# Optimization experiments

Measured on AMD Instinct MI355X. Metric: run time of the kernel, lower is better.

Reference implementation:

```python
import math
import jax, jax.numpy as jnp
from jax import lax


D_MODEL = 1024
BATCH = 4
SEQ = 8192
DEPTH = 4

N_MIXERS = 2
N_A = (DEPTH + 1) // 2
N_B = DEPTH // 2
A_HEADS = 16
A_QK_DIM = 64
A_V_DIM = 64
A_KV_RANK = 256
IDX_HEADS = 8
IDX_DIM = 64
TOPK_MAX = 256
A_SPLITS = [A_HEADS * A_QK_DIM,
            A_HEADS * A_QK_DIM + A_KV_RANK,
            A_HEADS * A_QK_DIM + A_KV_RANK + IDX_HEADS * IDX_DIM,
            A_HEADS * A_QK_DIM + A_KV_RANK + IDX_HEADS * IDX_DIM + IDX_DIM]
A_IN = A_SPLITS[-1] + IDX_HEADS
B_HEADS = 8
B_HEAD_DIM = 64
B_QK = 2 * B_HEADS * B_HEAD_DIM
B_IN = 3 * B_QK
REL_BUCKETS = 32
REL_MAX_DIST = 128
BIAS_HEADS = A_HEADS
D_FF = 4 * D_MODEL
Q_BLOCK = 128
LN_EPS = 1e-5
NEG = -1e30
DN_ALPHA = (2 * DEPTH) ** 0.25
DN_BETA = (8 * DEPTH) ** -0.25


def _layer_norm(x, g, b):
    xf = x.astype(jnp.float32)
    mu = jnp.mean(xf, -1, keepdims=True)
    var = jnp.mean(jnp.square(xf - mu), -1, keepdims=True)
    return ((xf - mu) * lax.rsqrt(var + LN_EPS)).astype(x.dtype) * g + b


def _rms_norm(x, g):
    xf = x.astype(jnp.float32)
    return (xf * lax.rsqrt(jnp.mean(xf * xf, -1, keepdims=True) + LN_EPS)).astype(x.dtype) * g


def _rel_bucket(dist):
    n = jnp.maximum(dist, 0)
    max_exact = REL_BUCKETS // 2
    nf = jnp.maximum(n, 1).astype(jnp.float32)
    large = max_exact + (jnp.log(nf / max_exact) / math.log(REL_MAX_DIST / max_exact)
                         * (REL_BUCKETS - max_exact)).astype(jnp.int32)
    large = jnp.minimum(large, REL_BUCKETS - 1)
    return jnp.where(n < max_exact, n, large)


def _to_blocks(a):
    B, S = a.shape[:2]
    return jnp.moveaxis(a.reshape(B, S // Q_BLOCK, Q_BLOCK, *a.shape[2:]), 1, 0)


def _from_blocks(a):
    nb, B, Q = a.shape[:3]
    return jnp.moveaxis(a, 0, 1).reshape(B, nb * Q, *a.shape[3:])


def _dsa_mixer(h, w_in, kv_norm, w_uk, w_uv, w_o, rel_bias):
    B, S, _ = h.shape
    topk = min(TOPK_MAX, S // 4)
    proj = h @ w_in
    q, ckv, iq, ik, iw = jnp.split(proj, A_SPLITS, axis=-1)
    q = q.reshape(B, S, A_HEADS, A_QK_DIM)
    ckv = _rms_norm(ckv, kv_norm)
    iq = iq.reshape(B, S, IDX_HEADS, IDX_DIM)
    iw = iw * (IDX_HEADS ** -0.5 * IDX_DIM ** -0.5)
    pos = jnp.arange(S, dtype=jnp.int32)

    def block(args):
        qb, iqb, iwb, tpos = args
        idx_logits = jnp.einsum('bqhd,bsd->bhqs', iqb, ik).astype(jnp.float32)
        score = jnp.einsum('bhqs,bqh->bqs', jax.nn.relu(idx_logits), iwb.astype(jnp.float32))
        causal = pos[None, :] <= tpos[:, None]
        score = jnp.where(causal[None], score, -jnp.inf)
        _, sel = lax.top_k(score, topk)
        valid = sel <= tpos[None, :, None]
        kv_sel = jax.vmap(lambda cb, ib: cb[ib])(ckv, sel)
        q_lat = jnp.einsum('bqhd,hdr->bqhr', qb, w_uk) * (A_QK_DIM ** -0.5)
        logits = jnp.einsum('bqhr,bqkr->bhqk', q_lat, kv_sel).astype(jnp.float32)
        bias = rel_bias[_rel_bucket(tpos[None, :, None] - sel)]
        logits = logits + jnp.transpose(bias, (0, 3, 1, 2))
        logits = jnp.where(valid[:, None], logits, NEG)
        p = jax.nn.softmax(logits, axis=-1).astype(h.dtype)
        o_lat = jnp.einsum('bhqk,bqkr->bqhr', p, kv_sel)
        return jnp.einsum('bqhr,hrd->bqhd', o_lat, w_uv)

    o = lax.map(block, (_to_blocks(q), _to_blocks(iq), _to_blocks(iw),
                        pos.reshape(S // Q_BLOCK, Q_BLOCK)))
    o = _from_blocks(o)
    return o.reshape(B, S, A_HEADS * A_V_DIM) @ w_o


def _diff_mixer(h, w_in, lam, subln_g, w_o, rel_bias, layer_idx):
    B, S, _ = h.shape
    lam_init = 0.8 - 0.6 * math.exp(-0.3 * layer_idx)
    proj = h @ w_in
    q, k, v = jnp.split(proj, 3, axis=-1)
    q = q.reshape(B, S, B_HEADS, 2, B_HEAD_DIM) * (B_HEAD_DIM ** -0.5)
    k = k.reshape(B, S, B_HEADS, 2, B_HEAD_DIM)
    v = v.reshape(B, S, B_HEADS, 2 * B_HEAD_DIM)
    lam_f = lam.astype(jnp.float32)
    lam_full = (jnp.exp(jnp.sum(lam_f[0] * lam_f[1])) - jnp.exp(jnp.sum(lam_f[2] * lam_f[3]))
                + lam_init)
    pos = jnp.arange(S, dtype=jnp.int32)

    def block(args):
        qb, tpos = args
        logits = jnp.einsum('bqhmd,bshmd->bhmqs', qb, k).astype(jnp.float32)
        bias = rel_bias[_rel_bucket(tpos[:, None] - pos[None, :])]
        bias = jnp.transpose(bias.reshape(Q_BLOCK, S, B_HEADS, 2), (2, 3, 0, 1))
        causal = pos[None, :] <= tpos[:, None]
        logits = jnp.where(causal, logits + bias, NEG)
        p = jax.nn.softmax(logits, axis=-1)
        a = p[:, :, 0] - lam_full * p[:, :, 1]
        return jnp.einsum('bhqs,bshe->bqhe', a.astype(h.dtype), v)

    o = _from_blocks(lax.map(block, (_to_blocks(q), pos.reshape(S // Q_BLOCK, Q_BLOCK))))
    o = _rms_norm(o, subln_g) * (1.0 - lam_init)
    return o.reshape(B, S, B_HEADS * 2 * B_HEAD_DIM) @ w_o


def _sqrelu_mlp(h, w1, w2):
    return jnp.square(jax.nn.relu(h @ w1)) @ w2


def setup_inputs(seed: int = 0) -> dict:
    key = jax.random.key(seed)
    ks = jax.random.split(key, 20)
    nrm = lambda k, shape, s: jax.random.normal(k, shape, jnp.float32) * s
    D = D_MODEL
    b_w_in = nrm(ks[10], (N_B, D, B_IN), D ** -0.5)
    b_w_in = b_w_in.at[..., 2 * B_QK:].multiply(DN_BETA)
    return {
        'x': nrm(ks[0], (BATCH, SEQ, D), 1.0),
        'c': nrm(ks[1], (BATCH, D), 1.0),
        'rel_bias': nrm(ks[2], (REL_BUCKETS, BIAS_HEADS), 0.5),
        'ada_w': nrm(ks[3], (DEPTH, D, 6 * D), 0.1 * D ** -0.5),
        'ada_b': nrm(ks[4], (DEPTH, 6 * D), 0.01),
        'ln_g': 1.0 + nrm(ks[5], (DEPTH, 2, D), 0.02),
        'ln_b': nrm(ks[6], (DEPTH, 2, D), 0.02),
        'a_w_in': nrm(ks[7], (N_A, D, A_IN), D ** -0.5),
        'a_kv_norm': 1.0 + nrm(ks[8], (N_A, A_KV_RANK), 0.02),
        'a_w_uk': nrm(ks[9], (N_A, A_HEADS, A_QK_DIM, A_KV_RANK), A_KV_RANK ** -0.5),
        'a_w_uv': nrm(ks[11], (N_A, A_HEADS, A_KV_RANK, A_V_DIM), DN_BETA * A_KV_RANK ** -0.5),
        'a_w_o': nrm(ks[12], (N_A, A_HEADS * A_V_DIM, D), DN_BETA * (A_HEADS * A_V_DIM) ** -0.5),
        'b_w_in': b_w_in,
        'b_lambda': nrm(ks[13], (N_B, 4, B_HEAD_DIM), 0.1),
        'b_subln': 1.0 + nrm(ks[14], (N_B, 2 * B_HEAD_DIM), 0.02),
        'b_w_o': nrm(ks[15], (N_B, B_QK, D), DN_BETA * B_QK ** -0.5),
        'mlp_w1': nrm(ks[16], (DEPTH, D, D_FF), D ** -0.5),
        'mlp_w2': nrm(ks[17], (DEPTH, D_FF, D), DN_BETA * D_FF ** -0.5),
    }


def reference(x, c, rel_bias, ada_w, ada_b, ln_g, ln_b,
              a_w_in, a_kv_norm, a_w_uk, a_w_uv, a_w_o,
              b_w_in, b_lambda, b_subln, b_w_o,
              mlp_w1, mlp_w2):
    mod = jnp.einsum('bd,lde->lbe', jax.nn.silu(c), ada_w) + ada_b[:, None]
    for i in range(DEPTH):
        sh_t, sc_t, g_t, sh_c, sc_c, g_c = [m[:, None] for m in jnp.split(mod[i], 6, axis=-1)]
        h = x * (1.0 + sc_t) + sh_t
        j = i // N_MIXERS
        if i % N_MIXERS == 0:
            y = _dsa_mixer(h, a_w_in[j], a_kv_norm[j], a_w_uk[j], a_w_uv[j], a_w_o[j], rel_bias)
        else:
            y = _diff_mixer(h, b_w_in[j], b_lambda[j], b_subln[j], b_w_o[j], rel_bias, i)
        x = _layer_norm(DN_ALPHA * x + (1.0 + g_t) * y, ln_g[i, 0], ln_b[i, 0])
        h = x * (1.0 + sc_c) + sh_c
        y = _sqrelu_mlp(h, mlp_w1[i], mlp_w2[i])
        x = _layer_norm(DN_ALPHA * x + (1.0 + g_c) * y, ln_g[i, 1], ln_b[i, 1])
    return x
```

## Files before the change

kernel.hip:

```cpp
#include <hip/hip_runtime.h>
#include <hip/hip_cooperative_groups.h>
#include <stdint.h>
#include <stdio.h>
namespace cg = cooperative_groups;

typedef unsigned short u16;
typedef short bf16x8 __attribute__((ext_vector_type(8)));
typedef short s16x4 __attribute__((ext_vector_type(4)));
typedef float f32x16 __attribute__((ext_vector_type(16)));
typedef float f32x4 __attribute__((ext_vector_type(4)));
typedef float f32x2 __attribute__((ext_vector_type(2)));
typedef __bf16 bf16x2_t __attribute__((ext_vector_type(2)));
typedef unsigned u32x4 __attribute__((ext_vector_type(4)));
typedef unsigned u32x2 __attribute__((ext_vector_type(2)));
typedef __attribute__((address_space(3))) s16x4* lds_s16x4_ptr;

#define DI __device__ __forceinline__
#ifndef PROBE_DUP
#define PROBE_DUP 0
#endif

constexpr int D = 1024, NBATCH = 4, S = 8192, T = NBATCH * S;
constexpr int A_INP = 1920;
constexpr float DN_ALPHA = 1.6817928305074292f;
// ... 498 lines not shown
    float wq[2][8];
#pragma unroll
    for (int qq = 0; qq < 2; qq++) {
      const float* wp = iw + (tb + tw + 2 * u + qq) * 8;
      f32x4 w0 = *(const f32x4*)wp, w1 = *(const f32x4*)(wp + 4);
#pragma unroll
      for (int h = 0; h < 4; h++) {
        wq[qq][h] = w0[h];
        wq[qq][4 + h] = w1[h];
      }
    }
    float thr[2] = {-INFINITY, -INFINITY};
    __builtin_amdgcn_wave_barrier();
    if (lane < 4) cnt[lane] = 0;
    __builtin_amdgcn_wave_barrier();
    const int nkb = (tw + 3) / 32 + 1;
    const u16* kp = ik + tb * 64 + lane * 8;
    bf16x8 ring[4][4];
#pragma unroll
    for (int i = 0; i < 4; i++) {
      const int kbn = (i < nkb) ? i : nkb - 1;
#pragma unroll
      for (int ks = 0; ks < 4; ks++) ring[i][ks] = *(const bf16x8*)(kp + (size_t)(kbn * 4 + ks) * 512);
    }
#pragma unroll 1
    for (int kb0 = 0; kb0 < nkb; kb0 += 4) {
#pragma unroll
      for (int i = 0; i < 4; i++) {
        const int kb = kb0 + i;
        {
          f32x16 acc;
#pragma unroll
          for (int r = 0; r < 16; r++) acc[r] = 0.f;
#pragma unroll
          for (int ks = 0; ks < 4; ks++) acc = mfma32(aq[ks], ring[i][ks], acc);
          {
            const int kbn = (kb + 4 < nkb) ? kb + 4 : nkb - 1;
#pragma unroll
            for (int ks = 0; ks < 4; ks++) ring[i][ks] = *(const bf16x8*)(kp + (size_t)(kbn * 4 + ks) * 512);
          }
          const int key = kb * 32 + l31;
#pragma unroll
          for (int qq = 0; qq < 2; qq++) {
            float s0 = 0.f, s1 = 0.f;
#pragma unroll
            for (int h = 0; h < 8; h += 2) {
              s0 = fmaf(wq[qq][h], relu_i(acc[8 * qq + h]), s0);
              s1 = fmaf(wq[qq][h + 1], relu_i(acc[8 * qq + h + 1]), s1);
            }
            float s = s0 + s1;
            s += 0.0f;
            const int tq = tw + 2 * u + qq;
            if (key <= tq && s >= thr[qq]) {
              const int qs = 2 * u + qq;
              const int pos = atomicAdd(&cnt[qs], 1);
              vals[qs * CAP + pos] = s;
              idxs[qs * CAP + pos] = (u16)key;
            }
          }
        }
      }
      __builtin_amdgcn_wave_barrier();
      const int c0 = cnt[0], c1 = cnt[1], c2 = cnt[2], c3 = cnt[3];
      if (c0 > CAP - 128 || c1 > CAP - 128 || c2 > CAP - 128 || c3 > CAP - 128) {
        float to[4] = {0.f, 0.f, 0.f, 0.f};
        compact4<false>(vals, idxs, cnt, lane, to);
        __builtin_amdgcn_wave_barrier();
        const int d0 = cnt[0], d1 = cnt[1], d2 = cnt[2], d3 = cnt[3];
        if (d0 > CAP - 256 || d1 > CAP - 256 || d2 > CAP - 256 || d3 > CAP - 256) {
          compact4<true>(vals, idxs, cnt, lane, to);
          __builtin_amdgcn_wave_barrier();
        }
        if (c0 > TOPK && u == 0) thr[0] = to[0];
        if (c1 > TOPK && u == 0) thr[1] = to[1];
        if (c2 > TOPK && u == 1) thr[0] = to[2];
        if (c3 > TOPK && u == 1) thr[1] = to[3];
      }
    }
    {
      const int c0 = cnt[0], c1 = cnt[1], c2 = cnt[2], c3 = cnt[3];
      if (c0 > TOPK || c1 > TOPK || c2 > TOPK || c3 > TOPK) {
        float to[4];
        compact4<true>(vals, idxs, cnt, lane, to);
        __builtin_amdgcn_wave_barrier();
      }
    }
#pragma unroll 1
    for (int qs = 0; qs < 4; qs++) {
      const int n = cnt[qs];
      u16* sp = sel + (tb + tw + qs) * 256;
#pragma unroll
      for (int j = 0; j < 4; j++) {
        const int e = j * 64 + lane;
        sp[e] = (e < n) ? idxs[qs * CAP + e] : (u16)0xffffu;
      }
    }
  }
}

DI void sparse_phase(const u16* __restrict__ q, const u16* __restrict__ ckvn, const u16* __restrict__ sel,
                     const u16* __restrict__ wuk, const u16* __restrict__ wuv, const float* __restrict__ rel_bias,
                     u16* scratch, u16* __restrict__ o, char* smem, int bid, int nb) {
  constexpr int GS = 264;
  const int tid = opq_tid(), lane = tid & 63, w = __builtin_amdgcn_readfirstlane(tid >> 6), l15 = lane & 15, g = lane >> 4;
  u16* G = (u16*)smem + (size_t)w * 32 * GS;
  int* lut = (int*)(smem + 4 * 32 * GS * 2);
  float* rb = (float*)(lut + 128);
  __syncthreads();
  if (tid < 128) lut[tid] = rel_bucket(tid);
  for (int i = tid; i < 512; i += 256) rb[i] = rel_bias[i] * LOG2E;
  __syncthreads();
  u16* ql = scratch + (size_t)bid * (16 * 16 * 256);
  const int nitems = NBATCH * (S / 16);
  for (int it = bid; it < nitems; it += nb) {
    const int b = it & 3, qg = it >> 2;
    const int t0 = qg * 16;
    const size_t tb = (size_t)b * S;
    for (int hh = 0; hh < 4; hh++) {
      const int h = 4 * w + hh;
      bf16x8 bq[2];
#pragma unroll
      for (int ks = 0; ks < 2; ks++) bq[ks] = *(const bf16x8*)(q + (tb + t0 + l15) * 1024 + h * 64 + ks * 32 + g * 8);
#pragma unroll 4
      for (int rt = 0; rt < 16; rt++) {
        f32x4 acc = {0.f, 0.f, 0.f, 0.f};
#pragma unroll
        for (int ks = 0; ks < 2; ks++) {
          bf16x8 a = *(const bf16x8*)(wuk + ((size_t)h * 256 + rt * 16 + l15) * 64 + ks * 32 + g * 8);
          acc = mfma16(a, bq[ks], acc);
        }
        u32x2 ov;
        ov[0] = pk2(acc[0] * (0.125f * LOG2E), acc[1] * (0.125f * LOG2E));
        ov[1] = pk2(acc[2] * (0.125f * LOG2E), acc[3] * (0.125f * LOG2E));
        *(u32x2*)(ql + ((size_t)l15 * 16 + h) * 256 + rt * 16 + 4 * g) = ov;
      }
    }
    __syncthreads();
    {
      const u16* selw = sel + (tb + t0 + 4 * w) * 256;
      const int l31 = lane & 31;
      const int q4 = l15 >> 2, p4 = l15 & 3;
      const u16* ckb = ckvn + tb * 256;
      int idx_c = selw[l31];
      int idx_n = selw[32 + l31];
      u32x4 gr[16];
#pragma unroll
      for (int i = 0; i < 16; i++) {
        int id = __shfl(idx_c, (lane >> 5) + 2 * i);
        id = (id == 0xffff) ? 0 : id;
        gr[i] = *(const u32x4*)(ckb + (unsigned)(id * 256 + l31 * 8));
      }
      bf16x8 qb[8];
      float m_run = NEGF, l_run = 0.f;
      f32x4 O[16];
#pragma unroll 1
      for (int st = 0; st < 32; st++) {
        const int qi = st >> 3, ch = st & 7;
        const int qloc = 4 * w + qi;
        const int t = t0 + qloc;
        if (ch == 0) {
#pragma unroll
          for (int ks = 0; ks < 8; ks++) qb[ks] = *(const bf16x8*)(ql + ((size_t)qloc * 16 + l15) * 256 + ks * 32 + g * 8);
          m_run = NEGF;
          l_run = 0.f;
#pragma unroll
          for (int rt = 0; rt < 16; rt++) O[rt] = (f32x4){0.f, 0.f, 0.f, 0.f};
        }
#pragma unroll
        for (int i = 0; i < 16; i++) *(u32x4*)&G[((lane >> 5) + 2 * i) * GS + l31 * 8] = gr[i];
        __builtin_amdgcn_wave_barrier();
        const int stn2 = (st + 2 < 32) ? st + 2 : 31;
        const int idx_nn = selw[stn2 * 32 + l31];
#pragma unroll
        for (int i = 0; i < 16; i++) {
          int id = __shfl(idx_n, (lane >> 5) + 2 * i);
          id = (id == 0xffff) ? 0 : id;
          gr[i] = *(const u32x4*)(ckb + (unsigned)(id * 256 + l31 * 8));
        }
        float lg[2][4];
#pragma unroll
        for (int kbk = 0; kbk < 2; kbk++) {
          f32x4 acc = {0.f, 0.f, 0.f, 0.f};
#pragma unroll
          for (int ks = 0; ks < 8; ks++) {
            bf16x8 a = *(const bf16x8*)&G[(16 * kbk + l15) * GS + ks * 32 + g * 8];
            acc = mfma16(a, qb[ks], acc);
            if (ks == 3) asm volatile("" ::: "memory");
          }
          asm volatile("" ::: "memory");
#pragma unroll
          for (int i = 0; i < 4; i++) {
            const int kid = __shfl(idx_c, 16 * kbk + 4 * g + i);
            float v = NEGF;
            if (kid != 0xffff) {
              int n = t - kid;
              n = n < 0 ? 0 : n;
              const int bk = n < 128 ? lut[n] : 31;
              v = acc[i] + rb[bk * 16 + l15];
            }
            lg[kbk][i] = v;
          }
        }
        float mx = fmaxf(fmaxf(fmaxf(lg[0][0], lg[0][1]), fmaxf(lg[0][2], lg[0][3])),
                         fmaxf(fmaxf(lg[1][0], lg[1][1]), fmaxf(lg[1][2], lg[1][3])));
        mx = fmaxf(mx, __shfl_xor(mx, 16));
        mx = fmaxf(mx, __shfl_xor(mx, 32));
        const float m_new = fmaxf(m_run, mx);
        const float scl = __builtin_amdgcn_exp2f(m_run - m_new);
        m_run = m_new;
        float ps = 0.f;
        float pe[8];
#pragma unroll
        for (int kbk = 0; kbk < 2; kbk++)
#pragma unroll
          for (int i = 0; i < 4; i++) {
            const float pv = __builtin_amdgcn_exp2f(lg[kbk][i] - m_new);
            pe[kbk * 4 + i] = pv;
            ps += pv;
          }
        l_run = l_run * scl + ps;
        u32x4 pw;
        pw[0] = pk2(pe[0], pe[1]);
        pw[1] = pk2(pe[2], pe[3]);
        pw[2] = pk2(pe[4], pe[5]);
        pw[3] = pk2(pe[6], pe[7]);
        const bf16x8 pB = __builtin_bit_cast(bf16x8, pw);
        if (__ballot(scl != 1.f)) {
#pragma unroll
          for (int rt = 0; rt < 16; rt++) O[rt] = O[rt] * scl;
        }
#pragma unroll
        for (int rt = 0; rt < 16; rt++) {
          const s16x4 lo = __builtin_amdgcn_ds_read_tr16_b64_v4i16((lds_s16x4_ptr)(&G[(4 * g + q4) * GS + rt * 16 + 4 * p4]));
          const s16x4 hi = __builtin_amdgcn_ds_read_tr16_b64_v4i16((lds_s16x4_ptr)(&G[(16 + 4 * g + q4) * GS + rt * 16 + 4 * p4]));
          const bf16x8 a = (bf16x8){lo[0], lo[1], lo[2], lo[3], hi[0], hi[1], hi[2], hi[3]};
          O[rt] = mfma16(a, pB, O[rt]);
          if ((rt & 3) == 3) asm volatile("" ::: "memory");
        }
        __builtin_amdgcn_wave_barrier();
        if (ch == 7) {
          float lt = l_run;
          lt += __shfl_xor(lt, 16);
          lt += __shfl_xor(lt, 32);
          const float inv = 1.f / lt;
#pragma unroll
          for (int rt = 0; rt < 16; rt++) {
            u32x2 ov;
            ov[0] = pk2(O[rt][0] * inv, O[rt][1] * inv);
            ov[1] = pk2(O[rt][2] * inv, O[rt][3] * inv);
            *(u32x2*)(ql + ((size_t)qloc * 16 + l15) * 256 + rt * 16 + 4 * g) = ov;
          }
        }
        idx_c = idx_n;
        idx_n = idx_nn;
      }
    }
    __syncthreads();
    for (int hh = 0; hh < 4; hh++) {
      const int h = 4 * w + hh;
      bf16x8 bo[8];
#pragma unroll
      for (int ks = 0; ks < 8; ks++) bo[ks] = *(const bf16x8*)(ql + ((size_t)l15 * 16 + h) * 256 + ks * 32 + g * 8);
#pragma unroll
      for (int et = 0; et < 4; et++) {
        f32x4 acc = {0.f, 0.f, 0.f, 0.f};
#pragma unroll
        for (int ks = 0; ks < 8; ks++) {
          bf16x8 a = *(const bf16x8*)(wuv + ((size_t)h * 64 + et * 16 + l15) * 256 + ks * 32 + g * 8);
          acc = mfma16(a, bo[ks], acc);
        }
        u32x2 ov;
        ov[0] = pk2(acc[0], acc[1]);
        ov[1] = pk2(acc[2], acc[3]);
        *(u32x2*)(o + (tb + t0 + l15) * 1024 + h * 64 + et * 16 + 4 * g) = ov;
      }
    }
    __syncthreads();
  }
}

DI void diffattn_phase(const u16* __restrict__ q, const u16* __restrict__ k, const u16* __restrict__ vT,
                       u16* __restrict__ o, const float* __restrict__ rel_bias, const float* __restrict__ lam,
                       const float* __restrict__ subln, int layer_idx, char* smem, int bid, int nb) {
  constexpr int KS = 136, VS = 72;
  u16* Ks = (u16*)smem;
  u16* Vs = Ks + 64 * KS;
  float* exch = (float*)smem;
  float* btab = (float*)(smem + 36 * 1024);
  int* lut = (int*)(smem + 36 * 1024 + 1040);
  float* misc = (float*)(smem + 36 * 1024 + 1040 + 512);
  const int tid = opq_tid(), lane = tid & 63, w = __builtin_amdgcn_readfirstlane(tid >> 6), l31 = lane & 31, lh = lane >> 5;
  const int qsub = w >> 1, m = w & 1;
  const float lam_init = 0.8f - 0.6f * expf(-0.3f * (float)layer_idx);
  __syncthreads();
  if (tid < 128) lut[tid] = rel_bucket(tid);
  if (w == 0) {
    float p1 = lam[lane] * lam[64 + lane], p2 = lam[128 + lane] * lam[192 + lane];
    p1 = wave_sum(p1);
    p2 = wave_sum(p2);
    if (lane == 0) misc[0] = expf(p1) - expf(p2) + lam_init;
  }
  __syncthreads();
  const float lam_full = misc[0];
  const int nitems = NBATCH * 8 * (S / 64);
  const int nrounds = (nitems + nb - 1) / nb;
  const int prow = pi_row(l31);
  for (int rd = 0; rd < nrounds; rd++) {
    const int it = rd * nb + ((rd & 1) ? (nb - 1 - bid) : bid);
    if (it >= nitems) continue;
    const int bh = it & 31, qb = (S / 64 - 1) - (it >> 5);
    const int b = bh >> 3, h = bh & 7;
    const int q0 = qb * 64, tq0 = q0 + 32 * qsub, t = tq0 + l31;
    const size_t tb = (size_t)b * S;
    __syncthreads();
    for (int i = tid; i < 258; i += 256) {
      const int n = i >> 1, mm = i & 1;
      const int bk = n < 128 ? lut[n] : 31;
      btab[i] = rel_bias[bk * 16 + 2 * h + mm] * LOG2E;
    }
    bf16x8 qf[4];
#pragma unroll
    for (int ks = 0; ks < 4; ks++) qf[ks] = *(const bf16x8*)(q + (tb + t) * 1024 + h * 128 + m * 64 + ks * 16 + lh * 8);
    f32x16 O[4];
#pragma unroll
    for (int et = 0; et < 4; et++)
#pragma unroll
      for (int r = 0; r < 16; r++) O[et][r] = 0.f;
    float m_run = NEGF, l_run = 0.f;
    const int nkt = qb + 1;
    u32x4 rk[4], rv[4];
    const u16* kp = k + tb * 1024 + h * 128;
    const u16* vp = vT + ((size_t)(b * 8 + h) * 128) * 8192;
#pragma unroll
    for (int i = 0; i < 4; i++) {
      const int id = tid + 256 * i;
      rk[i] = *(const u32x4*)(kp + (size_t)(id >> 4) * 1024 + (id & 15) * 8);
      rv[i] = *(const u32x4*)(vp + (size_t)(id >> 3) * 8192 + (id & 7) * 8);
    }
#pragma unroll
    for (int i = 0; i < 4; i++) {
      const int id = tid + 256 * i;
      *(u32x4*)&Ks[(id >> 4) * KS + (id & 15) * 8] = rk[i];
      *(u32x4*)&Vs[(id >> 3) * VS + (id & 7) * 8] = rv[i];
    }
    __syncthreads();
    const float cfar = btab[256 + m];
    for (int kt = 0; kt < nkt; kt++) {
      if (kt + 1 < nkt) {
#pragma unroll
        for (int i = 0; i < 4; i++) {
          const int id = tid + 256 * i;
          rk[i] = *(const u32x4*)(kp + (size_t)((kt + 1) * 64 + (id >> 4)) * 1024 + (id & 15) * 8);
          rv[i] = *(const u32x4*)(vp + (size_t)(id >> 3) * 8192 + (kt + 1) * 64 + (id & 7) * 8);
        }
      }
      const int s_tile = kt * 64;
      const int nblk = (s_tile + 32 <= tq0 + 31) ? 2 : 1;
#pragma unroll 1
      for (int kb = 0; kb < nblk; kb++) {
        f32x16 acc;
#pragma unroll
        for (int r = 0; r < 16; r++) acc[r] = 0.f;
#pragma unroll
        for (int ks = 0; ks < 4; ks++) {
          bf16x8 a = *(const bf16x8*)&Ks[(32 * kb + prow) * KS + m * 64 + ks * 16 + lh * 8];
          acc = mfma32(a, qf[ks], acc);
        }
        const int s0 = s_tile + 32 * kb;
        const bool nearb = (tq0 - (s0 + 31)) < 128;
        if (nearb) {
#pragma unroll
          for (int r = 0; r < 16; r++) {
            const int key = s0 + 16 * (r >> 3) + 8 * lh + (r & 7);
            const int n = t - key;
            const int nc = n < 0 ? 0 : (n > 128 ? 128 : n);
            const float bv = btab[nc * 2 + m];
            acc[r] = (n < 0) ? NEGF : acc[r] + bv;
          }
        } else {
#pragma unroll
          for (int r = 0; r < 16; r++) acc[r] += cfar;
        }
        float mx = acc[0];
#pragma unroll
        for (int r = 1; r < 16; r++) mx = fmaxf(mx, acc[r]);
        mx = fmaxf(mx, __shfl_xor(mx, 32));
        const float m_new = fmaxf(m_run, mx);
        const float scl = __builtin_amdgcn_exp2f(m_run - m_new);
        m_run = m_new;
        float ps = 0.f;
#pragma unroll
        for (int r = 0; r < 16; r++) {
          const float pv = __builtin_amdgcn_exp2f(acc[r] - m_new);
          acc[r] = pv;
          ps += pv;
        }
        l_run = l_run * scl + ps;
        if (__ballot(scl != 1.f)) {
#pragma unroll
          for (int et = 0; et < 4; et++)
#pragma unroll
            for (int r = 0; r < 16; r++) O[et][r] *= scl;
        }
#pragma unroll
        for (int s2 = 0; s2 < 2; s2++) {
          u32x4 pw;
          pw[0] = pk2(acc[8 * s2 + 0], acc[8 * s2 + 1]);
          pw[1] = pk2(acc[8 * s2 + 2], acc[8 * s2 + 3]);
          pw[2] = pk2(acc[8 * s2 + 4], acc[8 * s2 + 5]);
          pw[3] = pk2(acc[8 * s2 + 6], acc[8 * s2 + 7]);
          const bf16x8 pB = __builtin_bit_cast(bf16x8, pw);
#pragma unroll
          for (int et = 0; et < 4; et++) {
            bf16x8 a = *(const bf16x8*)&Vs[(32 * et + l31) * VS + 32 * kb + 16 * s2 + 8 * lh];
            O[et] = mfma32(a, pB, O[et]);
          }
        }
      }
      __syncthreads();
      if (kt + 1 < nkt) {
#pragma unroll
        for (int i = 0; i < 4; i++) {
          const int id = tid + 256 * i;
          *(u32x4*)&Ks[(id >> 4) * KS + (id & 15) * 8] = rk[i];
          *(u32x4*)&Vs[(id >> 3) * VS + (id & 7) * 8] = rv[i];
        }
        __syncthreads();
      }
    }
    float lt = l_run + __shfl_xor(l_run, 32);
    const float inv = 1.f / lt;
    if (m == 1) {
#pragma unroll
      for (int et = 0; et < 4; et++)
#pragma unroll
        for (int r = 0; r < 16; r++) {
          const int e = 32 * et + (r & 3) + 8 * (r >> 2) + 4 * lh;
          exch[(qsub * 128 + e) * 32 + l31] = O[et][r] * inv;
        }
    }
    __syncthreads();
    if (m == 0) {
      float ss = 0.f;
#pragma unroll
      for (int et = 0; et < 4; et++)
#pragma unroll
        for (int r = 0; r < 16; r++) {
          const int e = 32 * et + (r & 3) + 8 * (r >> 2) + 4 * lh;
          const float v = O[et][r] * inv - lam_full * exch[(qsub * 128 + e) * 32 + l31];
          O[et][r] = v;
          ss += v * v;
        }
      ss += __shfl_xor(ss, 32);
      const float rs = rsqrtf(ss * (1.f / 128.f) + LN_EPS);
      const float osc = 1.f - lam_init;
#pragma unroll
      for (int et = 0; et < 4; et++)
#pragma unroll
        for (int r4 = 0; r4 < 4; r4++) {
          const int e = 32 * et + 8 * r4 + 4 * lh;
          const f32x4 gv = *(const f32x4*)(subln + e);
          u32x2 ov;
          ov[0] = pk2(O[et][4 * r4 + 0] * rs * gv[0] * osc, O[et][4 * r4 + 1] * rs * gv[1] * osc);
          ov[1] = pk2(O[et][4 * r4 + 2] * rs * gv[2] * osc, O[et][4 * r4 + 3] * rs * gv[3] * osc);
          *(u32x2*)(o + (tb + t) * 1024 + h * 128 + e) = ov;
        }
    }
  }
}

#define XB_TMO      128
#define XB_XCNT(j)  (256  + 64 * (j))
#define XB_XSUB(j)  (1280 + 64 * (j))
#define XB_XGEN(j)  (2304 + 64 * (j))
#define XB_TOP      3328
#define XB_TOPGEN   3392
#define XCD_BAR_WORDS 3456
#define XB_SPIN_CAP (1u << 20)
#define LAS __attribute__((address_space(3)))
DI unsigned xb_ld(unsigned* p) { return __hip_atomic_load(p, __ATOMIC_RELAXED, __HIP_MEMORY_SCOPE_AGENT); }
DI unsigned xb_add(unsigned* p, unsigned v) { return __hip_atomic_fetch_add(p, v, __ATOMIC_RELAXED, __HIP_MEMORY_SCOPE_AGENT); }
DI unsigned xb_xcc_id() { return (unsigned)__builtin_amdgcn_s_getreg((3 << 11) | 20) & 0xFu; }
#define XB_SPIN(cond, bar) do { unsigned _sp = 0; while (cond) { __builtin_amdgcn_s_sleep(1); \
    if ((++_sp & 255u) == 0u) { if (xb_ld(&(bar)[XB_TMO])) break; if (_sp > XB_SPIN_CAP) { atomicAdd(&(bar)[XB_TMO], 1u); break; } } } } while (0)
struct XcdBarrier {
  unsigned* bar;
  unsigned x;
  volatile LAS unsigned* st;
};
DI XcdBarrier xcd_barrier_post(unsigned* bar, volatile LAS unsigned* st) {
  XcdBarrier b;
  b.bar = bar;
  b.x = xb_xcc_id();
  b.st = st;
  if (threadIdx.x == 0) (void)xb_add(&bar[XB_XCNT(b.x)], 1u);
  return b;
}
DI void xcd_barrier_complete(unsigned* bar, unsigned x, unsigned& nloc, unsigned& nx) {
  const unsigned G = gridDim.x * gridDim.y * gridDim.z;
  unsigned sum, cnt, mine, sp = 0u;
  for (;;) {
    sum = 0u; cnt = 0u; mine = 0u;
#pragma unroll
    for (unsigned j = 0; j < 16; ++j) {
      const unsigned c = xb_ld(&bar[XB_XCNT(j)]);
      sum += c;
      cnt += (c > 0u) ? 1u : 0u;
      mine = (j == x) ? c : mine;
    }
    if (sum == G) break;
    __builtin_amdgcn_s_sleep(1);
    if ((++sp & 255u) == 0u) { if (xb_ld(&bar[XB_TMO])) break; if (sp > XB_SPIN_CAP) { atomicAdd(&bar[XB_TMO], 1u); break; } }
  }
  nloc = mine > 0u ? mine : 1u;
  nx = cnt > 0u ? cnt : 1u;
}
DI void xcd_barrier(const XcdBarrier& b0) {
  asm volatile("s_waitcnt vmcnt(0)" ::: "memory");
  __syncthreads();
  if (threadIdx.x == 0) {
    XcdBarrier b = b0;
    b.x = __builtin_amdgcn_readfirstlane(xb_xcc_id());
    unsigned* bar = b.bar;
    asm volatile("" : "+s"(bar));
    __builtin_amdgcn_s_waitcnt(0);
    unsigned nloc = b.st[0], nx = b.st[1];
    if (nloc == 0u) { xcd_barrier_complete(bar, b.x, nloc, nx); b.st[0] = nloc; b.st[1] = nx; }
    const unsigned old = xb_add(&bar[XB_XSUB(b.x)], 1u);
    const unsigned gen = old / nloc;
    if (old + 1u == (gen + 1u) * nloc) {
      __builtin_amdgcn_fence(__ATOMIC_RELEASE, "agent");
      asm volatile("s_waitcnt vmcnt(0)" ::: "memory");
      const unsigned og = xb_add(&bar[XB_TOP], 1u);
      const unsigned tg = og / nx;
      if (og + 1u == (tg + 1u) * nx) xb_add(&bar[XB_TOPGEN], 1u);
      else XB_SPIN(xb_ld(&bar[XB_TOPGEN]) == tg, bar);
      __builtin_amdgcn_fence(__ATOMIC_ACQUIRE, "agent");
      xb_add(&bar[XB_XGEN(b.x)], 1u);
      asm volatile("s_waitcnt vmcnt(0)" ::: "memory");
    } else {
      XB_SPIN(xb_ld(&bar[XB_XGEN(b.x)]) == gen, bar);
      __builtin_amdgcn_fence(__ATOMIC_ACQUIRE, "agent");
      asm volatile("s_waitcnt vmcnt(0)" ::: "memory");
    }
  }
  __syncthreads();
}

#define DECL_WS_PTRS(ws) \
  u16* w_ain = (u16*)(ws + W_AIN); \
  u16* w_uk = (u16*)(ws + W_UK); \
  u16* w_uv = (u16*)(ws + W_UV); \
  u16* w_ao = (u16*)(ws + W_AO); \
  u16* w_bin = (u16*)(ws + W_BIN); \
  u16* w_bo = (u16*)(ws + W_BO); \
  u16* w_w1 = (u16*)(ws + W_W1); \
  u16* w_w2 = (u16*)(ws + W_W2); \
  float* mod = (float*)(ws + WS_MOD); \
  u16* hbuf = (u16*)(ws + WS_H); \
  char* big = ws + WS_BIG; \
  u16* qbuf = (u16*)(big + B_Q); \
  u16* iqbuf = (u16*)(big + B_IQ); \
  u16* ikbuf = (u16*)(big + B_IK); \
  float* iwbuf = (float*)(big + B_IW); \
  float* ckvraw = (float*)(big + B_CKVRAW); \
  u16* ckvn = (u16*)(big + B_CKVN); \
  u16* selbuf = (u16*)(big + B_SEL); \
  u16* kbuf = (u16*)(big + B_K); \
  u16* vtbuf = (u16*)(big + B_VT); \
  u16* obuf = (u16*)(big + B_O); \
  u16* hid = (u16*)big;

__global__ void __launch_bounds__(256, 2) hybrid_fwd(Params p) {
  __shared__ __attribute__((aligned(16))) char smem[LDS_BYTES];
  cg::grid_group grid = cg::this_grid();
  const int bid = blockIdx.x, nb = gridDim.x;
  char* ws = p.ws;
  unsigned* bar = (unsigned*)(ws + WS_BAR);
  volatile LAS unsigned* xst = (volatile LAS unsigned*)(smem + LDS_BYTES - 16);
  if (threadIdx.x < 2) xst[threadIdx.x] = 0u;
  __syncthreads();
  const XcdBarrier xb = xcd_barrier_post(bar, xst);

  {
  DECL_WS_PTRS(ws)
  (void)qbuf; (void)iqbuf; (void)ikbuf; (void)iwbuf; (void)ckvraw; (void)ckvn; (void)selbuf; (void)kbuf; (void)vtbuf; (void)obuf; (void)hid;
  tconv_phase(p.a_w_in, w_ain, 2, 1024, 1864, A_INP, smem, bid, nb);
  tconv_phase(p.a_w_uk, w_uk, 32, 64, 256, 256, smem, bid, nb);
  tconv_phase(p.a_w_uv, w_uv, 32, 256, 64, 64, smem, bid, nb);
  tconv_phase(p.a_w_o, w_ao, 2, 1024, 1024, 1024, smem, bid, nb);
  tconv_phase(p.b_w_in, w_bin, 2, 1024, 3072, 3072, smem, bid, nb);
  tconv_phase(p.b_w_o, w_bo, 2, 1024, 1024, 1024, smem, bid, nb);
  tconv_phase(p.mlp_w1, w_w1, 4, 1024, 4096, 4096, smem, bid, nb);
  tconv_phase(p.mlp_w2, w_w2, 4, 4096, 1024, 1024, smem, bid, nb);
  mod_phase(p, mod, smem, bid, nb);
  grid.sync();
  h0_phase(p.x, mod, hbuf, bid, nb);
  xcd_barrier(xb);
  }

#pragma unroll 1
  for (int sl = 0; sl < 8; sl++) {
    char* wsl = p.ws;
    asm volatile("" : "+s"(wsl));
    DECL_WS_PTRS(wsl)
    const int i = sl >> 1, j = i >> 1;
    const float* modi = mod + (size_t)i * 4 * 6144;
    const u16* Ares;
    const u16* Wres;
    int Kres, goff;
    if ((sl & 1) == 0) {
      if ((i & 1) == 0) {
        EpiArgs ea{};
        ea.o0 = qbuf; ea.f0 = ckvraw; ea.o1 = iqbuf; ea.o2 = ikbuf; ea.f1 = iwbuf;
        for (int rep = 0; rep < (PROBE_DUP == 4 ? 2 : 1); rep++) gemm_phase<EPI_AIN>(hbuf, w_ain + (size_t)j * A_INP * 1024, T, A_INP, 1024, ea, smem, bid, nb);
        xcd_barrier(xb);
        ckvnorm_phase(ckvraw, p.a_kv_norm + j * 256, ckvn, bid, nb);
        for (int rep = 0; rep < (PROBE_DUP == 2 ? 2 : 1); rep++) indexer_phase(iqbuf, ikbuf, iwbuf, selbuf, smem, bid, nb);
        xcd_barrier(xb);
        for (int rep = 0; rep < (PROBE_DUP == 3 ? 2 : 1); rep++) sparse_phase(qbuf, ckvn, selbuf, w_uk + (size_t)j * 16 * 256 * 64, w_uv + (size_t)j * 16 * 256 * 64, p.rel_bias,
                     hbuf, obuf, smem, bid, nb);
        xcd_barrier(xb);
        Wres = w_ao + (size_t)j * 1024 * 1024;
      } else {
        EpiArgs ea{};
        ea.o0 = qbuf; ea.o1 = kbuf; ea.o2 = vtbuf;
        for (int rep = 0; rep < (PROBE_DUP == 4 ? 2 : 1); rep++) gemm_phase<EPI_BIN>(hbuf, w_bin + (size_t)j * 3072 * 1024, T, 3072, 1024, ea, smem, bid, nb);
        xcd_barrier(xb);
        for (int rep = 0; rep < (PROBE_DUP == 1 ? 2 : 1); rep++) diffattn_phase(qbuf, kbuf, vtbuf, obuf, p.rel_bias, p.b_lambda + j * 256, p.b_subln + j * 128, i, smem, bid, nb);
        xcd_barrier(xb);
        Wres = w_bo + (size_t)j * 1024 * 1024;
      }
      Ares = obuf; Kres = 1024; goff = 2 * 1024;
    } else {
      EpiArgs ea{};
      ea.o0 = hid;
      for (int rep = 0; rep < (PROBE_DUP == 4 ? 2 : 1); rep++) gemm_phase<EPI_SQRELU>(hbuf, w_w1 + (size_t)i * 4096 * 1024, T, 4096, 1024, ea, smem, bid, nb);
      xcd_barrier(xb);
      Ares = hid; Wres = w_w2 + (size_t)i * 4096 * 1024; Kres = 4096; goff = 5 * 1024;
    }
    {
      EpiArgs ea{};
      ea.f0 = p.out;
      ea.xin = (sl == 0) ? p.x : (const float*)p.out;
      ea.g = modi + goff;
      gemm_phase<EPI_RES>(Ares, Wres, T, 1024, Kres, ea, smem, bid, nb);
    }
    xcd_barrier(xb);
    {
      const float* modn = ((sl & 1) == 0) ? modi : (i < 3 ? modi + 4 * 6144 : (const float*)nullptr);
      const int sh_off = ((sl & 1) == 0) ? 3 * 1024 : 0;
      ln_phase(p.out, p.ln_g + (size_t)(i * 2 + (sl & 1)) * 1024, p.ln_b + (size_t)(i * 2 + (sl & 1)) * 1024, modn, sh_off,
               hbuf, bid, nb);
    }
    xcd_barrier(xb);
  }
}

extern "C" void kernel_launch(void* const* d_in, const int* in_sizes, int n_in, void* d_out, int out_size, void* d_ws,
                              size_t ws_size, hipStream_t stream) {
  static int grid_blocks = 0;
  if (!grid_blocks) {
    int dev = 0, cus = 0, per_cu = 0;
    hipGetDevice(&dev);
    hipDeviceGetAttribute(&cus, hipDeviceAttributeMultiprocessorCount, dev);
    hipOccupancyMaxActiveBlocksPerMultiprocessor(&per_cu, hybrid_fwd, 256, 0);
    if (per_cu < 1) per_cu = 1;
    if (per_cu > 2) per_cu = 2;
    grid_blocks = cus * per_cu;
    if (grid_blocks > 512) grid_blocks = 512;
  }
  Params p{};
  p.x = (const float*)d_in[0];
  p.c = (const float*)d_in[1];
  p.rel_bias = (const float*)d_in[2];
  p.ada_w = (const float*)d_in[3];
  p.ada_b = (const float*)d_in[4];
  p.ln_g = (const float*)d_in[5];
  p.ln_b = (const float*)d_in[6];
  p.a_w_in = (const float*)d_in[7];
  p.a_kv_norm = (const float*)d_in[8];
  p.a_w_uk = (const float*)d_in[9];
  p.a_w_uv = (const float*)d_in[10];
  p.a_w_o = (const float*)d_in[11];
  p.b_w_in = (const float*)d_in[12];
  p.b_lambda = (const float*)d_in[13];
  p.b_subln = (const float*)d_in[14];
  p.b_w_o = (const float*)d_in[15];
  p.mlp_w1 = (const float*)d_in[16];
  p.mlp_w2 = (const float*)d_in[17];
  p.out = (float*)d_out;
  p.ws = (char*)d_ws;
  hipMemsetAsync((char*)d_ws + WS_BAR, 0, XCD_BAR_WORDS * 4, stream);
  void* args[] = {&p};
  hipError_t e = hipLaunchCooperativeKernel((void*)hybrid_fwd, dim3(grid_blocks), dim3(256), args, 0, stream);
  if (e != hipSuccess) fprintf(stderr, "cooperative launch failed: %s (grid %d)\n", hipGetErrorString(e), grid_blocks);
}
```

Baseline: 11.33 ms.

## Use lazy softmax rescaling with max folded into MFMA init; XCD-aware work mapping

The diff-attention inner loop now seeds the QK accumulator with the negated running max (plus far-bias) so the MFMA output is already max-shifted. The output and sum are rescaled only when a new block's max exceeds the reference by a threshold (lazy rescale). This removes per-block subtractions, the bias add and most O rescaling. Work items are also remapped so each XCD handles fixed batch-heads, pairing long and short causal query blocks, to improve L2 locality and balance. The threshold approach relies on exp2 values staying in range, and the static mapping assumes nb is divisible by 8 and evenly divides the query blocks.

Measured after the change: 11.23 ms. Within noise of the previous version (-0.9%).

```diff
diff --git a/kernel.hip b/kernel.hip
--- a/kernel.hip
+++ b/kernel.hip
@@ -824,13 +824,14 @@
   }
   __syncthreads();
   const float lam_full = misc[0];
-  const int nitems = NBATCH * 8 * (S / 64);
-  const int nrounds = (nitems + nb - 1) / nb;
+  const int xcd = bid & 7, loc = bid >> 3, nbx = nb >> 3;
+  const int rph = (S / 64) / nbx;
   const int prow = pi_row(l31);
-  for (int rd = 0; rd < nrounds; rd++) {
-    const int it = rd * nb + ((rd & 1) ? (nb - 1 - bid) : bid);
-    if (it >= nitems) continue;
-    const int bh = it & 31, qb = (S / 64 - 1) - (it >> 5);
+  for (int rd = 0; rd < 4 * rph; rd++) {
+    const int hh = rd / rph, r = rd - hh * rph;
+    const int bh = xcd + 8 * hh;
+    const int kk = r >> 1;
+    const int qb = (r & 1) ? (kk * nbx + loc) : ((S / 64 - 1) - kk * nbx - loc);
     const int b = bh >> 3, h = bh & 7;
     const int q0 = qb * 64, tq0 = q0 + 32 * qsub, t = tq0 + l31;
     const size_t tb = (size_t)b * S;
@@ -880,16 +881,19 @@
       const int nblk = (s_tile + 32 <= tq0 + 31) ? 2 : 1;
 #pragma unroll 1
       for (int kb = 0; kb < nblk; kb++) {
+        const int s0 = s_tile + 32 * kb;
+        const bool nearb = (tq0 - (s0 + 31)) < 128;
+        const bool first = (kt == 0) && (kb == 0);
+        const float mref = first ? 0.f : m_run;
+        const float cinit = nearb ? -mref : (cfar - mref);
         f32x16 acc;
 #pragma unroll
-        for (int r = 0; r < 16; r++) acc[r] = 0.f;
+        for (int r = 0; r < 16; r++) acc[r] = cinit;
 #pragma unroll
         for (int ks = 0; ks < 4; ks++) {
           bf16x8 a = *(const bf16x8*)&Ks[(32 * kb + prow) * KS + m * 64 + ks * 16 + lh * 8];
           acc = mfma32(a, qf[ks], acc);
         }
-        const int s0 = s_tile + 32 * kb;
-        const bool nearb = (tq0 - (s0 + 31)) < 128;
         if (nearb) {
 #pragma unroll
           for (int r = 0; r < 16; r++) {
@@ -899,31 +903,31 @@
             const float bv = btab[nc * 2 + m];
             acc[r] = (n < 0) ? NEGF : acc[r] + bv;
           }
-        } else {
-#pragma unroll
-          for (int r = 0; r < 16; r++) acc[r] += cfar;
         }
         float mx = acc[0];
 #pragma unroll
         for (int r = 1; r < 16; r++) mx = fmaxf(mx, acc[r]);
         mx = fmaxf(mx, __shfl_xor(mx, 32));
-        const float m_new = fmaxf(m_run, mx);
-        const float scl = __builtin_amdgcn_exp2f(m_run - m_new);
-        m_run = m_new;
+        if (first || __ballot(mx > 8.f)) {
+          const float dlt = first ? mx : fmaxf(mx, 0.f);
+          const float scl = __builtin_amdgcn_exp2f(-dlt);
+#pragma unroll
+          for (int r = 0; r < 16; r++) acc[r] -= dlt;
+#pragma unroll
+          for (int et = 0; et < 4; et++)
+#pragma unroll
+            for (int r = 0; r < 16; r++) O[et][r] *= scl;
+          l_run *= scl;
+          m_run = mref + dlt;
+        }
         float ps = 0.f;
 #pragma unroll
         for (int r = 0; r < 16; r++) {
-          const float pv = __builtin_amdgcn_exp2f(acc[r] - m_new);
+          const float pv = __builtin_amdgcn_exp2f(acc[r]);
           acc[r] = pv;
           ps += pv;
         }
-        l_run = l_run * scl + ps;
-        if (__ballot(scl != 1.f)) {
-#pragma unroll
-          for (int et = 0; et < 4; et++)
-#pragma unroll
-            for (int r = 0; r < 16; r++) O[et][r] *= scl;
-        }
+        l_run += ps;
 #pragma unroll
         for (int s2 = 0; s2 < 2; s2++) {
           u32x4 pw;
```
